# Performance work log

Measured on AMD Instinct MI355X. Metric: run time of the kernel, lower is better.

Reference implementation:

```python
import math
import jax, jax.numpy as jnp
from jax import lax
import numpy as np

D_MODEL = 1024
BATCH = 8
SEQ = 2048
DEPTH = 1
DEC_BATCH = 128
DEC_SEQ = 1

RMS_EPS = 1e-6
SC_DIM = D_MODEL
SC_WIDTH = 3
SSM_D_INNER = 2 * D_MODEL
SSM_HEAD_DIM = 64
SSM_HEADS = SSM_D_INNER // SSM_HEAD_DIM
SSM_STATE = 128
SSM_GROUPS = 4
SSM_CONV = 4
SSM_CHUNK = 128
SSM_CONV_DIM = SSM_D_INNER + 2 * SSM_GROUPS * SSM_STATE
MEM_LEN = 256
ATTN_HEADS = 4
ATTN_HEAD_DIM = D_MODEL // ATTN_HEADS
ATTN_DIM = ATTN_HEADS * ATTN_HEAD_DIM
N_BRANCHES = 3
FFN_HIDDEN = ((8 * D_MODEL // 3 + 255) // 256) * 256
IN_SIZES = (SC_DIM, SC_DIM, SC_DIM, SSM_D_INNER, SSM_CONV_DIM, SSM_HEADS, ATTN_DIM, N_BRANCHES * D_MODEL)
IN_COLS = sum(IN_SIZES)


def rmsnorm(x, w, eps=RMS_EPS):
    xf = x.astype(jnp.float32)
    y = xf * lax.rsqrt(jnp.mean(xf * xf, axis=-1, keepdims=True) + eps)
    return (y * w.astype(jnp.float32)).astype(x.dtype)


def group_rmsnorm(x, w, groups, eps=RMS_EPS):
    xf = x.astype(jnp.float32)
    shp = xf.shape
    xg = xf.reshape(shp[:-1] + (groups, shp[-1] // groups))
    xg = xg * lax.rsqrt(jnp.mean(xg * xg, axis=-1, keepdims=True) + eps)
    return (xg.reshape(shp) * w.astype(jnp.float32)).astype(x.dtype)


def causal_depthwise_conv(u, hist, w):
    width = w.shape[0]
    seq = u.shape[1]
    full = jnp.concatenate([hist.astype(u.dtype), u], axis=1)
    out = full[:, 0:seq] * w[0]
    for k in range(1, width):
        out = out + full[:, k:k + seq] * w[k]
    return out, full[:, seq:]


def ssd_chunked(xs, dt, a, bm, cm, s0):
    bsz, seq, nh, hd = xs.shape
    ng, ns = bm.shape[2], bm.shape[3]
    hpg = nh // ng
    q = SSM_CHUNK
    nc = seq // q
    f32 = jnp.float32
    xdt = (xs.astype(f32) * dt[..., None]).reshape(bsz, nc, q, ng, hpg, hd)
    br = bm.astype(f32).reshape(bsz, nc, q, ng, ns)
    cr = cm.astype(f32).reshape(bsz, nc, q, ng, ns)
    acum = jnp.cumsum((dt * a).reshape(bsz, nc, q, ng, hpg), axis=2)
    causal = jnp.tril(jnp.ones((q, q), dtype=bool))[:, :, None, None]
    seg = acum[:, :, :, None] - acum[:, :, None, :]
    lmat = jnp.exp(jnp.where(causal, seg, -jnp.inf))
    cb = jnp.einsum('bcign,bcjgn->bcijg', cr, br)
    y_diag = jnp.einsum('bcijg,bcijgh,bcjghp->bcighp', cb, lmat, xdt)
    decay_states = jnp.exp(acum[:, :, -1:] - acum)
    chunk_states = jnp.einsum('bcjgn,bcjgh,bcjghp->bcghpn', br, decay_states, xdt)
    chunk_decay = jnp.exp(acum[:, :, -1])

    def carry_step(s, inp):
        st, dec = inp
        return s * dec[..., None, None] + st, s

    s_init = s0.astype(f32).reshape(bsz, ng, hpg, hd, ns)
    s_final, s_prev = lax.scan(carry_step, s_init,
                               (jnp.moveaxis(chunk_states, 1, 0), jnp.moveaxis(chunk_decay, 1, 0)))
    s_prev = jnp.moveaxis(s_prev, 0, 1)
    y_off = jnp.einsum('bcign,bcghpn,bcigh->bcighp', cr, s_prev, jnp.exp(acum))
    y = (y_diag + y_off).reshape(bsz, seq, nh, hd)
    return y.astype(xs.dtype), s_final.reshape(bsz, nh, hd, ns).astype(s0.dtype)


def ssd_recurrent(xs, dt, a, bm, cm, s0):
    hpg = xs.shape[2] // bm.shape[2]
    f32 = jnp.float32

    def step(s, inp):
        xt, dtt, bt, ct = inp
        bh = jnp.repeat(bt, hpg, axis=1)
        ch = jnp.repeat(ct, hpg, axis=1)
        s = s * jnp.exp(dtt * a)[..., None, None] + (dtt[..., None] * xt)[..., None] * bh[:, :, None, :]
        return s, jnp.einsum('bhpn,bhn->bhp', s, ch)

    seqs = (jnp.moveaxis(xs.astype(f32), 1, 0), jnp.moveaxis(dt.astype(f32), 1, 0),
            jnp.moveaxis(bm.astype(f32), 1, 0), jnp.moveaxis(cm.astype(f32), 1, 0))
    s_final, ys = lax.scan(step, s0.astype(f32), seqs)
    return jnp.moveaxis(ys, 0, 1).astype(xs.dtype), s_final.astype(s0.dtype)


def mixer_block(xn, mem_k, mem_v, sc_hist, ssm_hist, ssm_s0, ssd_fn,
                w_in, sc_conv_w, w_sc_out, ssm_conv_w, ssm_conv_b, ssm_dt_bias, ssm_a_log, ssm_d,
                ssm_norm_w, w_ssm_out, w_attn_o, w_merge_o):
    bsz, seq, _ = xn.shape
    splits = [int(v) for v in np.cumsum(IN_SIZES)[:-1]]
    sc_b, sc_c, sc_x, z, xbc, dt_raw, q, gates = jnp.split(xn @ w_in, splits, axis=-1)
    conv_u, sc_new = causal_depthwise_conv(sc_c * sc_x, sc_hist, sc_conv_w)
    y_a = (sc_b * conv_u) @ w_sc_out
    xbc_c, ssm_conv_new = causal_depthwise_conv(xbc, ssm_hist, ssm_conv_w)
    xbc_c = jax.nn.silu(xbc_c + ssm_conv_b)
    xs, bm, cm = jnp.split(xbc_c, [SSM_D_INNER, SSM_D_INNER + SSM_GROUPS * SSM_STATE], axis=-1)
    xs = xs.reshape(bsz, seq, SSM_HEADS, SSM_HEAD_DIM)
    bm = bm.reshape(bsz, seq, SSM_GROUPS, SSM_STATE)
    cm = cm.reshape(bsz, seq, SSM_GROUPS, SSM_STATE)
    dt = jax.nn.softplus(dt_raw.astype(jnp.float32) + ssm_dt_bias.astype(jnp.float32))
    a = -jnp.exp(ssm_a_log.astype(jnp.float32))
    y_ssd, ssm_new = ssd_fn(xs, dt, a, bm, cm, ssm_s0)
    y_ssd = (y_ssd + ssm_d[:, None] * xs).reshape(bsz, seq, SSM_D_INNER) * jax.nn.silu(z)
    y_b = group_rmsnorm(y_ssd, ssm_norm_w, SSM_GROUPS) @ w_ssm_out
    qh = q.reshape(bsz, seq, ATTN_HEADS, ATTN_HEAD_DIM)
    scores = jnp.einsum('blhd,bmhd->bhlm', qh, mem_k).astype(jnp.float32) * (ATTN_HEAD_DIM ** -0.5)
    probs = jax.nn.softmax(scores, axis=-1).astype(mem_v.dtype)
    y_c = jnp.einsum('bhlm,bmhd->blhd', probs, mem_v).reshape(bsz, seq, ATTN_DIM) @ w_attn_o
    g_a, g_b, g_c = jnp.split(jax.nn.sigmoid(gates), N_BRANCHES, axis=-1)
    merged = g_a * y_a + g_b * y_b + g_c * y_c
    return merged @ w_merge_o, (sc_new, ssm_conv_new, ssm_new)


def swiglu(xn, w_gate, w_up, w_down):
    return (jax.nn.silu(xn @ w_gate) * (xn @ w_up)) @ w_down


def setup_inputs(seed: int = 0) -> dict:
    key = jax.random.key(seed)
    ks = jax.random.split(key, 32)
    f32 = jnp.float32

    def nrm(k, shape, scale):
        return jax.random.normal(k, shape, f32) * scale

    dt0 = jnp.exp(jax.random.uniform(ks[13], (DEPTH, SSM_HEADS), f32) * (math.log(0.1) - math.log(0.001)) + math.log(0.001))
    return {
        'x_prompt': nrm(ks[0], (BATCH, SEQ, D_MODEL), 1.0),
        'x_sample': nrm(ks[1], (DEC_BATCH, DEC_SEQ, D_MODEL), 1.0),
        'mem_prompt': nrm(ks[2], (BATCH, MEM_LEN, D_MODEL), 1.0),
        'cache_mem_k': nrm(ks[3], (DEPTH, DEC_BATCH, MEM_LEN, ATTN_HEADS, ATTN_HEAD_DIM), 1.0),
        'cache_mem_v': nrm(ks[4], (DEPTH, DEC_BATCH, MEM_LEN, ATTN_HEADS, ATTN_HEAD_DIM), 1.0),
        'state_conv': nrm(ks[5], (DEPTH, DEC_BATCH, SC_WIDTH - 1, SC_DIM), 1.0),
        'state_ssm_conv': nrm(ks[6], (DEPTH, DEC_BATCH, SSM_CONV - 1, SSM_CONV_DIM), 1.0),
        'state_ssm': nrm(ks[7], (DEPTH, DEC_BATCH, SSM_HEADS, SSM_HEAD_DIM, SSM_STATE), 0.2),
        'norm_mix_w': 1.0 + nrm(ks[8], (DEPTH, D_MODEL), 0.02),
        'w_in': nrm(ks[9], (DEPTH, D_MODEL, IN_COLS), D_MODEL ** -0.5),
        'sc_conv_w': nrm(ks[10], (DEPTH, SC_WIDTH, SC_DIM), SC_WIDTH ** -0.5),
        'w_sc_out': nrm(ks[11], (DEPTH, SC_DIM, D_MODEL), SC_DIM ** -0.5),
        'ssm_conv_w': nrm(ks[12], (DEPTH, SSM_CONV, SSM_CONV_DIM), SSM_CONV ** -0.5),
        'ssm_conv_b': nrm(ks[14], (DEPTH, SSM_CONV_DIM), 0.02),
        'ssm_dt_bias': dt0 + jnp.log(-jnp.expm1(-dt0)),
        'ssm_a_log': jnp.log(jax.random.uniform(ks[15], (DEPTH, SSM_HEADS), f32, 1.0, 16.0)),
        'ssm_d': 1.0 + nrm(ks[16], (DEPTH, SSM_HEADS), 0.1),
        'ssm_norm_w': 1.0 + nrm(ks[17], (DEPTH, SSM_D_INNER), 0.02),
        'w_ssm_out': nrm(ks[18], (DEPTH, SSM_D_INNER, D_MODEL), SSM_D_INNER ** -0.5),
        'norm_mem_w': 1.0 + nrm(ks[19], (DEPTH, D_MODEL), 0.02),
        'w_mem_k': nrm(ks[20], (DEPTH, D_MODEL, ATTN_DIM), D_MODEL ** -0.5),
        'w_mem_v': nrm(ks[21], (DEPTH, D_MODEL, ATTN_DIM), D_MODEL ** -0.5),
        'w_attn_o': nrm(ks[22], (DEPTH, ATTN_DIM, D_MODEL), ATTN_DIM ** -0.5),
        'w_merge_o': nrm(ks[23], (DEPTH, D_MODEL, D_MODEL), D_MODEL ** -0.5),
        'norm_ffn_w': 1.0 + nrm(ks[24], (DEPTH, D_MODEL), 0.02),
        'w_ffn_gate': nrm(ks[25], (DEPTH, D_MODEL, FFN_HIDDEN), D_MODEL ** -0.5),
        'w_ffn_up': nrm(ks[26], (DEPTH, D_MODEL, FFN_HIDDEN), D_MODEL ** -0.5),
        'w_ffn_down': nrm(ks[27], (DEPTH, FFN_HIDDEN, D_MODEL), FFN_HIDDEN ** -0.5),
        'norm_final_w': 1.0 + nrm(ks[28], (D_MODEL,), 0.02),
    }


def reference(x_prompt, x_sample, mem_prompt, cache_mem_k, cache_mem_v, state_conv, state_ssm_conv, state_ssm,
              norm_mix_w, w_in, sc_conv_w, w_sc_out, ssm_conv_w, ssm_conv_b, ssm_dt_bias, ssm_a_log, ssm_d,
              ssm_norm_w, w_ssm_out, norm_mem_w, w_mem_k, w_mem_v, w_attn_o, w_merge_o,
              norm_ffn_w, w_ffn_gate, w_ffn_up, w_ffn_down, norm_final_w):
    xp = x_prompt
    xs = x_sample
    bp = xp.shape[0]
    p_mk, p_mv, p_conv, p_ssmc, p_ssm = [], [], [], [], []
    s_conv, s_ssmc, s_ssm = [], [], []
    for l in range(DEPTH):
        layer_w = (w_in[l], sc_conv_w[l], w_sc_out[l], ssm_conv_w[l], ssm_conv_b[l], ssm_dt_bias[l], ssm_a_log[l],
                   ssm_d[l], ssm_norm_w[l], w_ssm_out[l], w_attn_o[l], w_merge_o[l])
        mem_n = rmsnorm(mem_prompt, norm_mem_w[l])
        mk = (mem_n @ w_mem_k[l]).reshape(bp, MEM_LEN, ATTN_HEADS, ATTN_HEAD_DIM)
        mv = (mem_n @ w_mem_v[l]).reshape(bp, MEM_LEN, ATTN_HEADS, ATTN_HEAD_DIM)
        h, (sc_p, ssmc_p, ssm_p) = mixer_block(
            rmsnorm(xp, norm_mix_w[l]), mk, mv,
            jnp.zeros((bp, SC_WIDTH - 1, SC_DIM), xp.dtype),
            jnp.zeros((bp, SSM_CONV - 1, SSM_CONV_DIM), xp.dtype),
            jnp.zeros((bp, SSM_HEADS, SSM_HEAD_DIM, SSM_STATE), xp.dtype),
            ssd_chunked, *layer_w)
        xp = xp + h
        xp = xp + swiglu(rmsnorm(xp, norm_ffn_w[l]), w_ffn_gate[l], w_ffn_up[l], w_ffn_down[l])
        p_mk.append(mk)
        p_mv.append(mv)
        p_conv.append(sc_p)
        p_ssmc.append(ssmc_p)
        p_ssm.append(ssm_p)
        h, (sc_s, ssmc_s, ssm_s) = mixer_block(
            rmsnorm(xs, norm_mix_w[l]), cache_mem_k[l], cache_mem_v[l],
            state_conv[l], state_ssm_conv[l], state_ssm[l],
            ssd_recurrent, *layer_w)
        xs = xs + h
        xs = xs + swiglu(rmsnorm(xs, norm_ffn_w[l]), w_ffn_gate[l], w_ffn_up[l], w_ffn_down[l])
        s_conv.append(sc_s)
# ... rest of the reference not shown
```

## Files before the change

kernel.hip:

```cpp
#ifndef HOST_EMU
#include <hip/hip_runtime.h>
#include <cstdio>
#include <cstdint>
#define DEV __device__ __forceinline__
#define DEVM __device__ __forceinline__
#define LAS __attribute__((address_space(3)))
#define GAS __attribute__((address_space(1)))
#endif

#ifndef CFG_BATCH
#define CFG_BATCH 8
#endif
#ifndef CFG_SEQ
#define CFG_SEQ 2048
#endif
#ifndef CFG_DEC
#define CFG_DEC 128
#endif
constexpr int D = 1024, BATCH = CFG_BATCH, SEQ = CFG_SEQ, DEC = CFG_DEC;
constexpr int MP = BATCH * SEQ;
constexpr int M_ALL = MP + 256;
constexpr int MT_ALL = M_ALL / 256, MT_P = MP / 256;
constexpr int MEM = 256, HEADS = 4, HD = 256;
constexpr int NCH = SEQ / 128;
// ... 81 lines not shown
#endif

DEV unsigned f2bf(float f) { unsigned u = __builtin_bit_cast(unsigned, f); return (u + 0x7fffu + ((u >> 16) & 1u)) >> 16; }
DEV unsigned pk2(float lo, float hi) { return cvt_pk_bf16(lo, hi); }
DEV float bflo(unsigned w) { return __builtin_bit_cast(float, w << 16); }
DEV float bfhi(unsigned w) { return __builtin_bit_cast(float, w & 0xffff0000u); }
DEV float bf1(bf16_t b) { return __builtin_bit_cast(float, (unsigned)b << 16); }
DEV float sigmoidf_(float x) { return fast_rcp(1.0f + fast_exp(-x)); }
DEV float siluf_(float x) { return x * fast_rcp(1.0f + fast_exp(-x)); }
DEV float softplusf_(float x) { return x > 20.f ? x : log1pf(expf(x)); }
DEV float wave_sum(float v) {
#pragma unroll
    for (int o = 1; o < 64; o <<= 1) v += SHFL_XOR(v, o);
    return v;
}
DEV u32x4 pack8(const f32x4& a, const f32x4& b) { u32x4 w; w.x = cvt_pk_bf16(a[0], a[1]); w.y = cvt_pk_bf16(a[2], a[3]); w.z = cvt_pk_bf16(b[0], b[1]); w.w = cvt_pk_bf16(b[2], b[3]); return w; }
DEV void unpack8(const u32x4& w, float (&o)[8]) { o[0] = bflo(w.x); o[1] = bfhi(w.x); o[2] = bflo(w.y); o[3] = bfhi(w.y); o[4] = bflo(w.z); o[5] = bfhi(w.z); o[6] = bflo(w.w); o[7] = bfhi(w.w); }

struct Params {
    const float* in[29];
    float* out;
    unsigned char* ws;
    int ph_lo, ph_hi, dup_ph, dup_sub;
};
enum { I_XP = 0, I_XS, I_MEM, I_CK, I_CV, I_SCONV, I_SSMCONV, I_SSM, I_NMIX, I_WIN, I_SCW, I_WSC, I_SSMCW, I_SSMCB, I_DTB, I_ALOG, I_SSMD, I_SSMNW, I_WSSM,
       I_NMEM, I_WMK, I_WMV, I_WAO, I_WMO, I_NFFN, I_WG, I_WU, I_WDN, I_NFIN };

namespace pg8 {
constexpr int BM = 256, BK = 64, HALF = 128, HTB = HALF * BK * 2, STAGE_BYTES = 8 * HTB, NXCD = 8, WGM = 8;
DEV int lds_byte(int r, int c) { const int st = (r >> 4) * 2 + (c >> 5), rr = r & 15, cc = c & 31, ob = rr * 64 + cc * 2; return st * 1024 + (ob ^ (((ob >> 9) & 1) << 5)); }
// ... 89 lines not shown
using pg8::Unit;

struct Frame {
    LAS unsigned char* lds;
    unsigned char* ws;
    const Params* P;
    float* out;
    int tid, lane, wave, G, bid;
    int dry, sub;
};
#define WSP(T, off) ((T*)(F.ws + (off)))

DEV void transpose_item(const float* W, int src_pitch, int k0, int n0, bf16_t* WT, size_t dst_pitch, int dst_row0, int dst_k, const float* kscale, LAS float* scr, int lane) {
    float v[32];
#pragma unroll
    for (int i = 0; i < 32; ++i) { const int kk = 2 * i + (lane >> 5); v[i] = W[(size_t)(k0 + kk) * src_pitch + n0 + (lane & 31)]; }
#pragma unroll
    for (int i = 0; i < 32; ++i) { const int kk = 2 * i + (lane >> 5); float x = v[i]; if (kscale) x *= kscale[k0 + kk]; scr[kk * 33 + (lane & 31)] = x; }
    WAVE_LDS_SYNC();
    const int c = lane & 7;
#pragma unroll
    for (int j = 0; j < 4; ++j) { const int n = (lane >> 3) + 8 * j; const LAS float* s = scr + (8 * c) * 33 + n;
        u32x4 o; o.x = pk2(s[0 * 33], s[1 * 33]); o.y = pk2(s[2 * 33], s[3 * 33]); o.z = pk2(s[4 * 33], s[5 * 33]); o.w = pk2(s[6 * 33], s[7 * 33]);
        *(u32x4*)(WT + (size_t)(dst_row0 + n) * dst_pitch + dst_k + 8 * c) = o; }
    WAVE_LDS_SYNC();
}
DEV int win_dst_row(int c) {
    if (c < 1024) return c;
    if (c < 2048) { const int j = (c - 1024) >> 7; return 1024 + 256 * j + ((c - 1024) & 127); }
    if (c < 3072) { const int j = (c - 2048) >> 7; return 1024 + 256 * j + 128 + ((c - 2048) & 127); }
    if (c < 8192) return c;
// ... 125 lines not shown
};
struct SchedP5 {
    const char* ACAT; const char* WCAT; int G, c;
    DEVM bool next(int i, Unit& u) const {
        const int su = i / 3, seg = i - 3 * su; const long L = (long)su * G + c;
        if (L >= MT_P * 4) return false;
        pg8::tile_of((int)L, MT_P, 4, u.pm, u.pn); u.kind = seg; u.nt = seg == 1 ? 32 : 16;
        const size_t koff = (seg == 0 ? 0 : (seg == 1 ? 1024 : 3072)) * 2;
        u.A = ACAT + (size_t)u.pm * 256 * 4096 * 2 + koff; u.B = WCAT + (size_t)u.pn * 256 * 4096 * 2 + koff; return true;
    }
};
struct EpiP5 {
    unsigned char* ws;
    DEVM void operator()(const f32x4 (&acc)[2][2][4][2], const Unit& u, int wr, int wc, int fr, int fq) const {
        const int row0 = u.pm * 256 + wr * 64 + fr, col0 = u.pn * 256 + wc * 32 + 8 * fq, seg = u.kind;
        const bf16_t* Gt = (const bf16_t*)(ws + WS_G) + seg * 1024; float* SC = (float*)(ws + WS_MSCR); bf16_t* MG = (bf16_t*)(ws + WS_MERGED);
#pragma unroll
        for (int ai = 0; ai < 2; ++ai)
#pragma unroll
            for (int m = 0; m < 4; ++m) { const size_t row = (size_t)(row0 + ai * 128 + m * 16);
#pragma unroll
                for (int bj = 0; bj < 2; ++bj) { const int col = col0 + bj * 128; float g[8]; unpack8(*(const u32x4*)(Gt + row * 3072 + col), g);
                    f32x4 v0 = acc[ai][bj][m][0], v1 = acc[ai][bj][m][1];
#pragma unroll
                    for (int e = 0; e < 4; ++e) { v0[e] *= g[e]; v1[e] *= g[4 + e]; }
                    float* sp = SC + row * 1024 + col;
                    if (seg > 0) { v0 += *(const f32x4*)sp; v1 += *(const f32x4*)(sp + 4); }
                    if (seg < 2) { *(f32x4*)sp = v0; *(f32x4*)(sp + 4) = v1; }
                    else *(u32x4*)(MG + row * 1024 + col) = pack8(v0, v1); } }
    }
};
struct SchedPlain {
    const char* A; const char* B; int nM, nN, nt, G, c; size_t pitchB;
    DEVM bool next(int i, Unit& u) const {
        const long L = (long)i * G + c; if (L >= nM * nN) return false;
        pg8::tile_of((int)L, nM, nN, u.pm, u.pn); u.kind = 0; u.nt = nt; u.A = A + (size_t)u.pm * 256 * pitchB; u.B = B + (size_t)u.pn * 256 * pitchB; return true;
    }
};
struct EpiP6 {
    unsigned char* ws; const float* xp; const float* xs;
    DEVM void operator()(const f32x4 (&acc)[2][2][4][2], const Unit& u, int wr, int wc, int fr, int fq) const {
        const int row0 = u.pm * 256 + wr * 64 + fr, col0 = u.pn * 256 + wc * 32 + 8 * fq;
        float* X2 = (float*)(ws + WS_XP2); bf16_t* X2B = (bf16_t*)(ws + WS_XP2B); float* SS = (float*)ws + CW_SS2;
#pragma unroll
        for (int ai = 0; ai < 2; ++ai)
#pragma unroll
            for (int m = 0; m < 4; ++m) { const int row = row0 + ai * 128 + m * 16; float s = 0.f;
                const float* xr = row < MP ? xp + (size_t)row * D : (row < MP + DEC ? xs + (size_t)(row - MP) * D : nullptr);
#pragma unroll
                for (int bj = 0; bj < 2; ++bj) { const int col = col0 + bj * 128; f32x4 v0 = acc[ai][bj][m][0], v1 = acc[ai][bj][m][1];
                    if (xr) { v0 += *(const f32x4*)(xr + col); v1 += *(const f32x4*)(xr + col + 4); }
                    s += (v0[0] * v0[0] + v0[1] * v0[1]) + (v0[2] * v0[2] + v0[3] * v0[3]) + (v1[0] * v1[0] + v1[1] * v1[1]) + (v1[2] * v1[2] + v1[3] * v1[3]);
                    float* o = X2 + (size_t)row * 1024 + col; *(f32x4*)o = v0; *(f32x4*)(o + 4) = v1;
                    *(u32x4*)(X2B + (size_t)row * 1024 + col) = pack8(v0, v1); }
                s += SHFL_XOR(s, 16); s += SHFL_XOR(s, 32);
                if (fq == 0) ATOMIC_ADD_F32(SS + row, s); }
    }
};
struct EpiP7 {
    unsigned char* ws;
    DEVM void operator()(const f32x4 (&acc)[2][2][4][2], const Unit& u, int wr, int wc, int fr, int fq) const {
        const int row0 = u.pm * 256 + wr * 64 + fr, col0 = u.pn * 128 + wc * 32 + 8 * fq;
        const float* SS2 = (const float*)ws + CW_SS2; bf16_t* H = (bf16_t*)(ws + WS_HID);
#pragma unroll
        for (int ai = 0; ai < 2; ++ai)
#pragma unroll
            for (int m = 0; m < 4; ++m) { const int row = row0 + ai * 128 + m * 16; const float rs = fast_rsqrt(SS2[row] * (1.f / 1024.f) + EPS);
                f32x4 h0, h1;
#pragma unroll
                for (int e = 0; e < 4; ++e) { h0[e] = siluf_(rs * acc[ai][0][m][0][e]) * (rs * acc[ai][1][m][0][e]); h1[e] = siluf_(rs * acc[ai][0][m][1][e]) * (rs * acc[ai][1][m][1][e]); }
                *(u32x4*)(H + (size_t)row * FF + col0) = pack8(h0, h1); }
    }
};
struct EpiP8 {
    unsigned char* ws; float* out;
    DEVM void operator()(const f32x4 (&acc)[2][2][4][2], const Unit& u, int wr, int wc, int fr, int fq) const {
        const int row0 = u.pm * 256 + wr * 64 + fr, col0 = u.pn * 256 + wc * 32 + 8 * fq;
        const float* X2 = (const float*)(ws + WS_XP2); float* SS = (float*)ws + CW_SS3;
#pragma unroll
        for (int ai = 0; ai < 2; ++ai)
#pragma unroll
            for (int m = 0; m < 4; ++m) { const int row = row0 + ai * 128 + m * 16; float s = 0.f;
                float* orow = row < MP + DEC ? out + O_YP + (size_t)row * D : (float*)(ws + WS_DUMP) + (size_t)(row - MP) * D;
#pragma unroll
                for (int bj = 0; bj < 2; ++bj) { const int col = col0 + bj * 128; const float* x = X2 + (size_t)row * 1024 + col;
                    const f32x4 v0 = acc[ai][bj][m][0] + *(const f32x4*)x, v1 = acc[ai][bj][m][1] + *(const f32x4*)(x + 4);
                    s += (v0[0] * v0[0] + v0[1] * v0[1]) + (v0[2] * v0[2] + v0[3] * v0[3]) + (v1[0] * v1[0] + v1[1] * v1[1]) + (v1[2] * v1[2] + v1[3] * v1[3]);
                    *(f32x4*)(orow + col) = v0; *(f32x4*)(orow + col + 4) = v1; }
                s += SHFL_XOR(s, 16); s += SHFL_XOR(s, 32);
                if (fq == 0) ATOMIC_ADD_F32(SS + row, s); }
    }
};


template <bool AF32, bool SUMSQ>
DEV void skinny_core(Frame& F, const void* A_, size_t lda, const bf16_t* B, size_t ldb, int K, f32x4 (&acc)[2][2], float& ssq) {
    const int tid = F.tid, w = F.wave, l15 = F.lane & 15, lq = F.lane >> 4;
    LAS bf16_t* BL = (LAS bf16_t*)F.lds;
    const bf16_t* ap = (const bf16_t*)A_ + (size_t)(16 * w + l15) * lda + 8 * lq;
    const float* apf = (const float*)A_ + (size_t)(16 * w + l15) * lda + 8 * lq;
    const int r0 = tid >> 5, ch = tid & 31;
    u32x4 st[4];
#pragma unroll
    for (int hf = 0; hf < 2; ++hf)
#pragma unroll
        for (int nf = 0; nf < 2; ++nf) acc[hf][nf] = (f32x4){0.f, 0.f, 0.f, 0.f};
    BLOCK_SYNC();
#pragma unroll
// ... 42 lines not shown
        else if (pn < 32) { bf16_t* o = WSP(bf16_t, WS_XBC) + (size_t)row * XBCW + (pn - 20) * 256 + cb; *(u32x2*)o = pack4(v0); *(u32x2*)(o + 128) = pack4(v1); }
        else if (pn < 48) {
#pragma unroll
            for (int e = 0; e < 4; ++e) { v0[e] = sigmoidf_(v0[e]); v1[e] = sigmoidf_(v1[e]); }
            bf16_t* o = WSP(bf16_t, WS_G) + (size_t)row * 3072 + (pn - 36) * 256 + cb; *(u32x2*)o = pack4(v0); *(u32x2*)(o + 128) = pack4(v1); }
        else if (cg == 0) { const f32x4 b = *(const f32x4*)(F.P->in[I_DTB] + cb); f32x4 d;
#pragma unroll
            for (int e = 0; e < 4; ++e) d[e] = softplusf_(v0[e] + b[e]);
            *(f32x4*)(WSP(float, WS_DT) + (size_t)row * 32 + cb) = d; } }
}
DEV void sk_merge_item(Frame& F, int item) {
    const int pc = item >> 3, kc = item & 7, pn = pc >> 2, cg = pc & 3, w = F.wave, l15 = F.lane & 15, lq = F.lane >> 4, s = 16 * w + l15, row = MP + s;
    const int seg = kc < 2 ? 0 : (kc < 6 ? 1 : 2), koff = 512 * kc;
    f32x4 acc[2][2]; float dummy = 0.f;
    skinny_core<false, false>(F, WSP(const bf16_t, WS_ACAT) + (size_t)MP * 4096 + koff, 4096, WSP(const bf16_t, WS_WCAT) + (size_t)(pn * 256 + 32 * cg) * 4096 + koff, 4096, 512, acc, dummy);
    if (s < DEC) { float* SM = (float*)F.ws + CW_SM + (size_t)s * 1024;
#pragma unroll
        for (int hf = 0; hf < 2; ++hf)
#pragma unroll
            for (int nf = 0; nf < 2; ++nf) { const int col = pn * 256 + 128 * hf + 32 * cg + 16 * nf + 4 * lq; const u32x2 g = *(const u32x2*)(WSP(const bf16_t, WS_G) + (size_t)row * 3072 + seg * 1024 + col);
                ATOMIC_ADD_F32(SM + col, bflo(g.x) * acc[hf][nf][0]); ATOMIC_ADD_F32(SM + col + 1, bfhi(g.x) * acc[hf][nf][1]);
                ATOMIC_ADD_F32(SM + col + 2, bflo(g.y) * acc[hf][nf][2]); ATOMIC_ADD_F32(SM + col + 3, bfhi(g.y) * acc[hf][nf][3]); } }
}
DEV void sk_mergeo_item(Frame& F, int item) {
    const int pc = item >> 2, kc = item & 3, pn = pc >> 2, cg = pc & 3, w = F.wave, l15 = F.lane & 15, lq = F.lane >> 4, s = 16 * w + l15;
    f32x4 acc[2][2]; float dummy = 0.f;
    skinny_core<true, false>(F, (const float*)F.ws + CW_SM + 256 * kc, 1024, WSP(const bf16_t, WS_WMO) + (size_t)(pn * 256 + 32 * cg) * 1024 + 256 * kc, 1024, 256, acc, dummy);
    if (s < DEC) { float* X = WSP(float, WS_XP2) + (size_t)(MP + s) * 1024;
#pragma unroll
        for (int hf = 0; hf < 2; ++hf)
#pragma unroll
            for (int nf = 0; nf < 2; ++nf) { const int col = pn * 256 + 128 * hf + 32 * cg + 16 * nf + 4 * lq;
#pragma unroll
                for (int e = 0; e < 4; ++e) ATOMIC_ADD_F32(X + col + e, acc[hf][nf][e]); } }
}
DEV void sk_up_item(Frame& F, int item) {
    const int pn = item >> 2, cg = item & 3, w = F.wave, l15 = F.lane & 15, lq = F.lane >> 4, row = MP + 16 * w + l15;
    f32x4 acc[2][2]; float ssq = 0.f;
    skinny_core<true, true>(F, WSP(const float, WS_XP2) + (size_t)MP * 1024, 1024, WSP(const bf16_t, WS_WGU) + (size_t)(pn * 256 + 32 * cg) * 1024, 1024, 1024, acc, ssq);
    ssq += SHFL_XOR(ssq, 16); ssq += SHFL_XOR(ssq, 32);
    const float rs = fast_rsqrt(ssq * (1.f / 1024.f) + EPS);
#pragma unroll
    for (int nf = 0; nf < 2; ++nf) { f32x4 h;
#pragma unroll
        for (int e = 0; e < 4; ++e) h[e] = siluf_(rs * acc[0][nf][e]) * (rs * acc[1][nf][e]);
        *(u32x2*)(WSP(bf16_t, WS_HID) + (size_t)row * FF + pn * 128 + 32 * cg + 16 * nf + 4 * lq) = pack4(h); }
}
DEV void sk_down_item(Frame& F, int item) {
    const int pc = item / 11, kc = item - 11 * pc, pn = pc >> 2, cg = pc & 3, w = F.wave, l15 = F.lane & 15, lq = F.lane >> 4, s = 16 * w + l15;
    f32x4 acc[2][2]; float dummy = 0.f;
    skinny_core<false, false>(F, WSP(const bf16_t, WS_HID) + (size_t)MP * FF + 256 * kc, FF, WSP(const bf16_t, WS_WD) + (size_t)(pn * 256 + 32 * cg) * FF + 256 * kc, FF, 256, acc, dummy);
    if (s < DEC) { float* O = F.out + O_YS + (size_t)s * D;
#pragma unroll
        for (int hf = 0; hf < 2; ++hf)
#pragma unroll
            for (int nf = 0; nf < 2; ++nf) { const int col = pn * 256 + 128 * hf + 32 * cg + 16 * nf + 4 * lq;
#pragma unroll
                for (int e = 0; e < 4; ++e) ATOMIC_ADD_F32(O + col + e, acc[hf][nf][e]); } }
}
DEV void copy_sample_rows(Frame& F, const float* src, float* dst) {
    for (int i = F.bid * 512 + F.tid; i < DEC * 256; i += F.G * 512) ((f32x4*)dst)[i] = ((const f32x4*)src)[i];
}

DEV void conv8(const bf16_t* XBC, int rowbase, int t, int col, const float* cw, const float* cbias, float (&o)[8]) {
    const f32x4 b0 = *(const f32x4*)(cbias + col), b1 = *(const f32x4*)(cbias + col + 4);
    float a[8] = {b0[0], b0[1], b0[2], b0[3], b1[0], b1[1], b1[2], b1[3]};
#pragma unroll
// ... 177 lines not shown
DEV void s_ssmconv_state_item(Frame& F, int s) {
    const bf16_t* XBC = WSP(const bf16_t, WS_XBC) + (size_t)(MP + s) * XBCW; const float* hist = F.P->in[I_SSMCONV] + (size_t)s * 3 * XBCW; float* o = F.out + O_SSSMC + (size_t)s * 3 * XBCW;
    for (int i = F.tid; i < XBCW; i += 512) { o[i] = hist[XBCW + i]; o[XBCW + i] = hist[2 * XBCW + i]; o[2 * XBCW + i] = bf1(XBC[i]); }
}
DEV void s_ssd_item(Frame& F, int item) {
    const int g = item & 3, s = item >> 2, tid = F.tid, row = MP + s;
    LAS float* xc = (LAS float*)F.lds;
    LAS float* yb = xc + 768;
    LAS float* red = yb + 512;
    const bf16_t* XBC = WSP(const bf16_t, WS_XBC) + (size_t)row * XBCW; const float* hist = F.P->in[I_SSMCONV] + (size_t)s * 3 * XBCW;
    const float* cw = F.P->in[I_SSMCW]; const float* cbias = F.P->in[I_SSMCB];
    const int n4 = (tid & 31) * 4, pb = tid >> 5;
    const float* s0 = F.P->in[I_SSM] + ((size_t)s * 32 + 8 * g) * 8192 + pb * 128 + n4; float* s1 = F.out + O_SSSM + ((size_t)s * 32 + 8 * g) * 8192 + pb * 128 + n4;
    f32x4 so[4];
#pragma unroll
    for (int k = 0; k < 4; ++k) so[k] = *(const f32x4*)(s0 + 16 * k * 128);
    BLOCK_SYNC();
    for (int i = tid; i < 768; i += 512) { const int col = i < 512 ? g * 512 + i : (i < 640 ? DIN + g * 128 + (i - 512) : DIN + 512 + g * 128 + (i - 640));
        const float v = cbias[col] + cw[col] * hist[col] + cw[XBCW + col] * hist[XBCW + col] + cw[2 * XBCW + col] * hist[2 * XBCW + col] + cw[3 * XBCW + col] * bf1(XBC[col]);
        xc[i] = siluf_(v); }
    BLOCK_SYNC();
    const f32x4 Bv = *(const LAS f32x4*)(xc + 512 + n4), Cv = *(const LAS f32x4*)(xc + 640 + n4);
    const bf16_t* Z = WSP(const bf16_t, WS_ACAT) + (size_t)row * 4096 + 1024;
#pragma unroll 1
    for (int hq = 0; hq < 8; ++hq) { const int h = 8 * g + hq; const float dt = WSP(const float, WS_DT)[(size_t)row * 32 + h];
        const float dA = expf(dt * (-expf(F.P->in[I_ALOG][h]))), Dh = F.P->in[I_SSMD][h];
        f32x4 sn_[4];
#pragma unroll
        for (int k = 0; k < 4; ++k) sn_[k] = so[k];
        if (hq < 7) {
#pragma unroll
            for (int k = 0; k < 4; ++k) so[k] = *(const f32x4*)(s0 + (size_t)(hq + 1) * 8192 + 16 * k * 128); }
#pragma unroll
        for (int k = 0; k < 4; ++k) { const int p = pb + 16 * k; const float xv = xc[hq * 64 + p], dx = dt * xv; f32x4 sn;
#pragma unroll
            for (int e = 0; e < 4; ++e) sn[e] = sn_[k][e] * dA + dx * Bv[e];
            *(f32x4*)(s1 + (size_t)hq * 8192 + 16 * k * 128) = sn;
            float y = (sn[0] * Cv[0] + sn[1] * Cv[1]) + (sn[2] * Cv[2] + sn[3] * Cv[3]);
            y += SHFL_XOR(y, 1); y += SHFL_XOR(y, 2); y += SHFL_XOR(y, 4); y += SHFL_XOR(y, 8); y += SHFL_XOR(y, 16);
            if ((tid & 31) == 0) { y += Dh * xv; yb[hq * 64 + p] = y * siluf_(bf1(Z[h * 64 + p])); } } }
    BLOCK_SYNC();
    const float yv = yb[tid]; const float ssw = wave_sum(yv * yv);
    if (F.lane == 0) red[F.wave] = ssw;
    BLOCK_SYNC();
    float tot = 0.f;
#pragma unroll
    for (int i = 0; i < 8; ++i) tot += red[i];
    const float rs = fast_rsqrt(tot * (1.f / 512.f) + EPS);
    if (!F.dry) WSP(bf16_t, WS_ACAT)[(size_t)row * 4096 + 1024 + g * 512 + tid] = (bf16_t)f2bf(yv * rs * F.P->in[I_SSMNW][g * 512 + tid]);
}
DEV void s_attn_item(Frame& F, int item) {
    const int h = item & 3, s = item >> 2, tid = F.tid, lane = F.lane, w = F.wave, row = MP + s;
    LAS float* sc = (LAS float*)F.lds;
    LAS float* part = sc + 256;
    bf16_t* QO = WSP(bf16_t, WS_ACAT) + (size_t)row * 4096 + 3072 + h * HD;
    const float* Kc = F.P->in[I_CK] + ((size_t)s * MEM * HEADS + h) * HD + 4 * lane; const float* Vc = F.P->in[I_CV] + ((size_t)s * MEM * HEADS + h) * HD + 4 * lane;
    BLOCK_SYNC();
    const u32x2 qw = *(const u32x2*)(QO + 4 * lane); const float q0 = bflo(qw.x), q1 = bfhi(qw.x), q2 = bflo(qw.y), q3 = bfhi(qw.y);
#pragma unroll 1
    for (int i0 = 0; i0 < 32; i0 += 8) { f32x4 kv[8];
#pragma unroll
        for (int u = 0; u < 8; ++u) kv[u] = *(const f32x4*)(Kc + (size_t)(32 * w + i0 + u) * (HEADS * HD));
#pragma unroll
        for (int u = 0; u < 8; ++u) { const float d = wave_sum((kv[u][0] * q0 + kv[u][1] * q1) + (kv[u][2] * q2 + kv[u][3] * q3)); if (lane == 0) sc[32 * w + i0 + u] = d * 0.0625f; } }
    BLOCK_SYNC();
    if (w == 0) { const f32x4 v = *(const LAS f32x4*)(sc + 4 * lane); float mx = fmaxf(fmaxf(v[0], v[1]), fmaxf(v[2], v[3]));
#pragma unroll
        for (int o = 1; o < 64; o <<= 1) mx = fmaxf(mx, SHFL_XOR(mx, o));
        f32x4 p; float sm = 0.f;
#pragma unroll
        for (int e = 0; e < 4; ++e) { p[e] = expf(v[e] - mx); sm += p[e]; }
        sm = wave_sum(sm); const float inv = 1.f / sm;
        *(LAS f32x4*)(sc + 4 * lane) = p * inv; }
    BLOCK_SYNC();
    f32x4 acc = (f32x4){0.f, 0.f, 0.f, 0.f};
#pragma unroll 1
    for (int i0 = 0; i0 < 32; i0 += 8) { f32x4 vv[8];
#pragma unroll
        for (int u = 0; u < 8; ++u) vv[u] = *(const f32x4*)(Vc + (size_t)(32 * w + i0 + u) * (HEADS * HD));
#pragma unroll
        for (int u = 0; u < 8; ++u) acc += vv[u] * sc[32 * w + i0 + u]; }
    *(LAS f32x4*)(part + w * 256 + 4 * lane) = acc;
    BLOCK_SYNC();
    if (tid < 256 && !F.dry) { float o = 0.f;
#pragma unroll
        for (int k = 0; k < 8; ++k) o += part[k * 256 + tid];
        QO[tid] = (bf16_t)f2bf(o); }
}

DEV void p3_scan(Frame& F) {
    bf16_t* CH = WSP(bf16_t, WS_CHST); const float* CDEC = WSP(const float, WS_CDEC);
    const int ntask = BATCH * 32 * 64 * 32;
    for (int i = F.bid * 512 + F.tid; i < ntask; i += F.G * 512) {
        const int n4 = (i & 31) * 4, p = (i >> 5) & 63, h = (i >> 11) & 31, b = i >> 16;
// ... 87 lines not shown
            u32x2 o; o.x = pk2(bflo(k.x) * rs * wv[0], bfhi(k.x) * rs * wv[1]); o.y = pk2(bflo(k.y) * rs * wv[2], bfhi(k.y) * rs * wv[3]);
            if (!F.dry) *(u32x2*)(Zrow + g * 512 + cidx) = o; }
}

DEV void p9_final(Frame& F) {
    const int gw = F.bid * 8 + F.wave, NGW = F.G * 8, lane = F.lane; const float* SS3 = (const float*)F.ws + CW_SS3; const f32x4* wv = (const f32x4*)F.P->in[I_NFIN] + lane;
    for (int m = gw; m < MP + DEC; m += NGW) { f32x4* x = (f32x4*)(F.out + O_YP + (size_t)m * D) + lane; f32x4 v[4]; float rs;
#pragma unroll
        for (int j = 0; j < 4; ++j) v[j] = x[64 * j];
        if (m < MP) rs = fast_rsqrt(SS3[m] * (1.f / 1024.f) + EPS);
        else { float s = 0.f;
#pragma unroll
            for (int j = 0; j < 4; ++j) s += (v[j][0] * v[j][0] + v[j][1] * v[j][1]) + (v[j][2] * v[j][2] + v[j][3] * v[j][3]);
            rs = fast_rsqrt(wave_sum(s) * (1.f / 1024.f) + EPS); }
#pragma unroll
        for (int j = 0; j < 4; ++j) { const f32x4 ww = wv[64 * j]; f32x4 o = v[j] * rs; o = o * ww; x[64 * j] = o; } }
}

constexpr int N_PHASES = 10;
#ifndef PH_MASK
#define PH_MASK 0x3ff
#endif
#define PH_ON(k) ((PH_MASK >> (k)) & 1)
DEV void run_phase(const Frame& F0, int ph) {
    if (!((PH_MASK >> ph) & 1)) return;
    Frame F = F0;
    OPAQUE_V(F.tid); OPAQUE_S(F.bid); OPAQUE_S(F.G);
    F.lane = F.tid & 63; F.wave = RFL(F.tid >> 6);
    const int G = F.G, bid = F.bid;
    if (ph == 0) { p0_prep(F); }
    else if (ph == 1) {
// ... 17 lines not shown
            if (F.sub & 32) pstate_item(Fi, r); }
    } else if (ph == 3) { p3_scan(F); }
    else if (ph == 4) {
        constexpr int N_OUT = BATCH * NCH * 4, TOT = N_OUT + DEC * 4;
        const int nk = bid < TOT ? (TOT - 1 - bid) / G + 1 : 0;
        for (int k = 0; k < nk; ++k) { const int r = bid + ((bid & 1) ? nk - 1 - k : k) * G; Frame Fi = F; OPAQUE_V(Fi.tid); Fi.lane = Fi.tid & 63;
            if (r < N_OUT) { if (F.sub & 1) ssd_out_item(Fi, r); } else { if (F.sub & 8) s_ssd_item(Fi, r - N_OUT); } }
    }
    else if (ph == 5) {
        SchedP5 S{(const char*)(F.ws + WS_ACAT), (const char*)(F.ws + WS_WCAT), G, bid}; EpiP5 E{F.ws};
        copy_sample_rows(F, F.P->in[I_XS], WSP(float, WS_XP2) + (size_t)MP * 1024);
        for (int it = bid; it < 128; it += G) sk_merge_item(F, it);
        BLOCK_SYNC();
        pg8::gemm_phase(F.lds, 4096, S, E);
    } else if (ph == 6) {
        SchedPlain S{(const char*)(F.ws + WS_MERGED), (const char*)(F.ws + WS_WMO), MT_P, 4, 16, G, bid, (size_t)1024 * 2}; EpiP6 E{F.ws, F.P->in[I_XP], F.P->in[I_XS]};
        for (int it = bid; it < 64; it += G) sk_mergeo_item(F, it);
        BLOCK_SYNC();
        pg8::gemm_phase(F.lds, 1024, S, E);
    } else if (ph == 7) {
        SchedPlain S{(const char*)(F.ws + WS_XP2B), (const char*)(F.ws + WS_WGU), MT_P, GU_TILES, 16, G, bid, (size_t)1024 * 2}; EpiP7 E{F.ws};
        copy_sample_rows(F, WSP(const float, WS_XP2) + (size_t)MP * 1024, F.out + O_YS);
        { const int hb = G / 2; if (bid >= hb) for (int it = bid - hb; it < GU_TILES * 4; it += G - hb) sk_up_item(F, it); }
        BLOCK_SYNC();
        pg8::gemm_phase(F.lds, 1024, S, E);
    } else if (ph == 8) {
        SchedPlain S{(const char*)(F.ws + WS_HID), (const char*)(F.ws + WS_WD), MT_P, 4, FF / 64, G, bid, (size_t)FF * 2}; EpiP8 E{F.ws, F.out};
        for (int it = bid; it < 176; it += G) sk_down_item(F, it);
        BLOCK_SYNC();
        pg8::gemm_phase(F.lds, FF, S, E);
    } else if (ph == 9) { p9_final(F); }
}

#ifndef HOST_EMU
#define XB_TMO      128
#define XB_XCNT(j)  (256  + 64 * (j))
#define XB_XSUB(j)  (1280 + 64 * (j))
#define XB_XGEN(j)  (2304 + 64 * (j))
#define XB_TOP      3328
#define XB_TOPGEN   3392
#define XCD_BAR_WORDS 3456
#define XB_SPIN_CAP (1u << 18)
// ... 103 lines not shown
```

Measured before the change: 1.473 ms.

## Shrink epilogue traffic with bf16 scratch and residual, prefetching, nontemporal access

The merge-GEMM epilogue now keeps its running partial sums in bf16 instead of fp32. The residual stream after the mixer is stored only as bf16, and the FFN-down epilogue reads that bf16 copy instead of a separate fp32 buffer. The P5, P6 and P8 epilogues double-buffer their gate, scratch and residual loads one row-step ahead. Nontemporal loads and stores are used for streaming data: weight transposes, SSM state, memory K/V and the final norm output. A dry flag also suppresses atomics and stores in dry runs. The goal is less HBM traffic and more hidden latency in the epilogues, at the cost of bf16 rounding in the partial sums and the residual.

```diff
diff --git a/kernel.hip b/kernel.hip
--- a/kernel.hip
+++ b/kernel.hip
@@ -119,6 +119,11 @@
     for (int o = 1; o < 64; o <<= 1) v += SHFL_XOR(v, o);
     return v;
 }
+#ifndef HOST_EMU
+DEV f32x4 ld_nt(const float* p) { return __builtin_nontemporal_load((const f32x4*)p); }
+DEV float ld_nt1(const float* p) { return __builtin_nontemporal_load(p); }
+DEV void st_nt_f(void* p, const f32x4& v) { __builtin_nontemporal_store(v, (f32x4*)p); }
+#endif
 DEV u32x4 pack8(const f32x4& a, const f32x4& b) { u32x4 w; w.x = cvt_pk_bf16(a[0], a[1]); w.y = cvt_pk_bf16(a[2], a[3]); w.z = cvt_pk_bf16(b[0], b[1]); w.w = cvt_pk_bf16(b[2], b[3]); return w; }
 DEV void unpack8(const u32x4& w, float (&o)[8]) { o[0] = bflo(w.x); o[1] = bfhi(w.x); o[2] = bflo(w.y); o[3] = bfhi(w.y); o[4] = bflo(w.z); o[5] = bfhi(w.z); o[6] = bflo(w.w); o[7] = bfhi(w.w); }
 
@@ -238,7 +243,7 @@
 DEV void transpose_item(const float* W, int src_pitch, int k0, int n0, bf16_t* WT, size_t dst_pitch, int dst_row0, int dst_k, const float* kscale, LAS float* scr, int lane) {
     float v[32];
 #pragma unroll
-    for (int i = 0; i < 32; ++i) { const int kk = 2 * i + (lane >> 5); v[i] = W[(size_t)(k0 + kk) * src_pitch + n0 + (lane & 31)]; }
+    for (int i = 0; i < 32; ++i) { const int kk = 2 * i + (lane >> 5); v[i] = ld_nt1(W + (size_t)(k0 + kk) * src_pitch + n0 + (lane & 31)); }
 #pragma unroll
     for (int i = 0; i < 32; ++i) { const int kk = 2 * i + (lane >> 5); float x = v[i]; if (kscale) x *= kscale[k0 + kk]; scr[kk * 33 + (lane & 31)] = x; }
     WAVE_LDS_SYNC();
@@ -394,20 +399,25 @@
     unsigned char* ws;
     DEVM void operator()(const f32x4 (&acc)[2][2][4][2], const Unit& u, int wr, int wc, int fr, int fq) const {
         const int row0 = u.pm * 256 + wr * 64 + fr, col0 = u.pn * 256 + wc * 32 + 8 * fq, seg = u.kind;
-        const bf16_t* Gt = (const bf16_t*)(ws + WS_G) + seg * 1024; float* SC = (float*)(ws + WS_MSCR); bf16_t* MG = (bf16_t*)(ws + WS_MERGED);
-#pragma unroll
-        for (int ai = 0; ai < 2; ++ai)
-#pragma unroll
-            for (int m = 0; m < 4; ++m) { const size_t row = (size_t)(row0 + ai * 128 + m * 16);
-#pragma unroll
-                for (int bj = 0; bj < 2; ++bj) { const int col = col0 + bj * 128; float g[8]; unpack8(*(const u32x4*)(Gt + row * 3072 + col), g);
-                    f32x4 v0 = acc[ai][bj][m][0], v1 = acc[ai][bj][m][1];
-#pragma unroll
-                    for (int e = 0; e < 4; ++e) { v0[e] *= g[e]; v1[e] *= g[4 + e]; }
-                    float* sp = SC + row * 1024 + col;
-                    if (seg > 0) { v0 += *(const f32x4*)sp; v1 += *(const f32x4*)(sp + 4); }
-                    if (seg < 2) { *(f32x4*)sp = v0; *(f32x4*)(sp + 4) = v1; }
-                    else *(u32x4*)(MG + row * 1024 + col) = pack8(v0, v1); } }
+        const bf16_t* Gt = (const bf16_t*)(ws + WS_G) + seg * 1024 + col0; bf16_t* SC = (bf16_t*)(ws + WS_MSCR) + col0; bf16_t* MG = (bf16_t*)(ws + WS_MERGED) + col0;
+        u32x4 gq[2][2], sq[2][2];
+#define P5_LOAD(st_, buf_) do { const size_t row_ = (size_t)(row0 + ((st_) >> 2) * 128 + ((st_) & 3) * 16); \
+            gq[buf_][0] = *(const u32x4*)(Gt + row_ * 3072); gq[buf_][1] = *(const u32x4*)(Gt + row_ * 3072 + 128); \
+            if (seg > 0) { sq[buf_][0] = *(const u32x4*)(SC + row_ * 1024); sq[buf_][1] = *(const u32x4*)(SC + row_ * 1024 + 128); } } while (0)
+        P5_LOAD(0, 0);
+#pragma unroll
+        for (int st = 0; st < 8; ++st) { const int ai = st >> 2, m = st & 3, cb_ = st & 1; const size_t row = (size_t)(row0 + ai * 128 + m * 16);
+            if (st < 7) P5_LOAD(st + 1, cb_ ^ 1);
+#pragma unroll
+            for (int bj = 0; bj < 2; ++bj) { float g[8]; unpack8(gq[cb_][bj], g);
+                f32x4 v0 = acc[ai][bj][m][0], v1 = acc[ai][bj][m][1];
+#pragma unroll
+                for (int e = 0; e < 4; ++e) { v0[e] *= g[e]; v1[e] *= g[4 + e]; }
+                if (seg > 0) { float p[8]; unpack8(sq[cb_][bj], p);
+#pragma unroll
+                    for (int e = 0; e < 4; ++e) { v0[e] += p[e]; v1[e] += p[4 + e]; } }
+                *(u32x4*)((seg < 2 ? SC : MG) + row * 1024 + bj * 128) = pack8(v0, v1); } }
+#undef P5_LOAD
     }
 };
 struct SchedPlain {
@@ -418,23 +428,25 @@
     }
 };
 struct EpiP6 {
-    unsigned char* ws; const float* xp; const float* xs;
+    unsigned char* ws; const float* xp; const float* xs; int dry;
     DEVM void operator()(const f32x4 (&acc)[2][2][4][2], const Unit& u, int wr, int wc, int fr, int fq) const {
         const int row0 = u.pm * 256 + wr * 64 + fr, col0 = u.pn * 256 + wc * 32 + 8 * fq;
-        float* X2 = (float*)(ws + WS_XP2); bf16_t* X2B = (bf16_t*)(ws + WS_XP2B); float* SS = (float*)ws + CW_SS2;
-#pragma unroll
-        for (int ai = 0; ai < 2; ++ai)
-#pragma unroll
-            for (int m = 0; m < 4; ++m) { const int row = row0 + ai * 128 + m * 16; float s = 0.f;
-                const float* xr = row < MP ? xp + (size_t)row * D : (row < MP + DEC ? xs + (size_t)(row - MP) * D : nullptr);
-#pragma unroll
-                for (int bj = 0; bj < 2; ++bj) { const int col = col0 + bj * 128; f32x4 v0 = acc[ai][bj][m][0], v1 = acc[ai][bj][m][1];
-                    if (xr) { v0 += *(const f32x4*)(xr + col); v1 += *(const f32x4*)(xr + col + 4); }
-                    s += (v0[0] * v0[0] + v0[1] * v0[1]) + (v0[2] * v0[2] + v0[3] * v0[3]) + (v1[0] * v1[0] + v1[1] * v1[1]) + (v1[2] * v1[2] + v1[3] * v1[3]);
-                    float* o = X2 + (size_t)row * 1024 + col; *(f32x4*)o = v0; *(f32x4*)(o + 4) = v1;
-                    *(u32x4*)(X2B + (size_t)row * 1024 + col) = pack8(v0, v1); }
-                s += SHFL_XOR(s, 16); s += SHFL_XOR(s, 32);
-                if (fq == 0) ATOMIC_ADD_F32(SS + row, s); }
+        bf16_t* X2B = (bf16_t*)(ws + WS_XP2B) + col0; float* SS = (float*)ws + CW_SS2; const float* xb = xp + col0;
+        f32x4 xq[2][4];
+#define P6_LOAD(st_, buf_) do { const float* xr_ = xb + (size_t)(row0 + ((st_) >> 2) * 128 + ((st_) & 3) * 16) * D; \
+            xq[buf_][0] = *(const f32x4*)xr_; xq[buf_][1] = *(const f32x4*)(xr_ + 4); xq[buf_][2] = *(const f32x4*)(xr_ + 128); xq[buf_][3] = *(const f32x4*)(xr_ + 132); } while (0)
+        P6_LOAD(0, 0);
+#pragma unroll
+        for (int st = 0; st < 8; ++st) { const int ai = st >> 2, m = st & 3, cb_ = st & 1, row = row0 + ai * 128 + m * 16; float sacc = 0.f;
+            if (st < 7) P6_LOAD(st + 1, cb_ ^ 1);
+#pragma unroll
+            for (int bj = 0; bj < 2; ++bj) { const f32x4 v0 = acc[ai][bj][m][0] + xq[cb_][2 * bj], v1 = acc[ai][bj][m][1] + xq[cb_][2 * bj + 1];
+                sacc += (v0[0] * v0[0] + v0[1] * v0[1]) + (v0[2] * v0[2] + v0[3] * v0[3]) + (v1[0] * v1[0] + v1[1] * v1[1]) + (v1[2] * v1[2] + v1[3] * v1[3]);
+                *(u32x4*)(X2B + (size_t)row * 1024 + bj * 128) = pack8(v0, v1); }
+            sacc += SHFL_XOR(sacc, 16); sacc += SHFL_XOR(sacc, 32);
+            if (fq == 0 && !dry) ATOMIC_ADD_F32(SS + row, sacc); }
+#undef P6_LOAD
+        (void)xs;
     }
 };
 struct EpiP7 {
@@ -442,36 +454,40 @@
     DEVM void operator()(const f32x4 (&acc)[2][2][4][2], const Unit& u, int wr, int wc, int fr, int fq) const {
         const int row0 = u.pm * 256 + wr * 64 + fr, col0 = u.pn * 128 + wc * 32 + 8 * fq;
         const float* SS2 = (const float*)ws + CW_SS2; bf16_t* H = (bf16_t*)(ws + WS_HID);
-#pragma unroll
-        for (int ai = 0; ai < 2; ++ai)
-#pragma unroll
-            for (int m = 0; m < 4; ++m) { const int row = row0 + ai * 128 + m * 16; const float rs = fast_rsqrt(SS2[row] * (1.f / 1024.f) + EPS);
-                f32x4 h0, h1;
-#pragma unroll
-                for (int e = 0; e < 4; ++e) { h0[e] = siluf_(rs * acc[ai][0][m][0][e]) * (rs * acc[ai][1][m][0][e]); h1[e] = siluf_(rs * acc[ai][0][m][1][e]) * (rs * acc[ai][1][m][1][e]); }
-                *(u32x4*)(H + (size_t)row * FF + col0) = pack8(h0, h1); }
+        float rsv[8];
+#pragma unroll
+        for (int st = 0; st < 8; ++st) rsv[st] = SS2[row0 + (st >> 2) * 128 + (st & 3) * 16];
+#pragma unroll
+        for (int st = 0; st < 8; ++st) { const int ai = st >> 2, m = st & 3, row = row0 + ai * 128 + m * 16; const float rs = fast_rsqrt(rsv[st] * (1.f / 1024.f) + EPS);
+            f32x4 h0, h1;
+#pragma unroll
+            for (int e = 0; e < 4; ++e) { h0[e] = siluf_(rs * acc[ai][0][m][0][e]) * (rs * acc[ai][1][m][0][e]); h1[e] = siluf_(rs * acc[ai][0][m][1][e]) * (rs * acc[ai][1][m][1][e]); }
+            *(u32x4*)(H + (size_t)row * FF + col0) = pack8(h0, h1); }
     }
 };
 struct EpiP8 {
-    unsigned char* ws; float* out;
+    unsigned char* ws; float* out; int dry;
     DEVM void operator()(const f32x4 (&acc)[2][2][4][2], const Unit& u, int wr, int wc, int fr, int fq) const {
         const int row0 = u.pm * 256 + wr * 64 + fr, col0 = u.pn * 256 + wc * 32 + 8 * fq;
-        const float* X2 = (const float*)(ws + WS_XP2); float* SS = (float*)ws + CW_SS3;
-#pragma unroll
-        for (int ai = 0; ai < 2; ++ai)
-#pragma unroll
-            for (int m = 0; m < 4; ++m) { const int row = row0 + ai * 128 + m * 16; float s = 0.f;
-                float* orow = row < MP + DEC ? out + O_YP + (size_t)row * D : (float*)(ws + WS_DUMP) + (size_t)(row - MP) * D;
-#pragma unroll
-                for (int bj = 0; bj < 2; ++bj) { const int col = col0 + bj * 128; const float* x = X2 + (size_t)row * 1024 + col;
-                    const f32x4 v0 = acc[ai][bj][m][0] + *(const f32x4*)x, v1 = acc[ai][bj][m][1] + *(const f32x4*)(x + 4);
-                    s += (v0[0] * v0[0] + v0[1] * v0[1]) + (v0[2] * v0[2] + v0[3] * v0[3]) + (v1[0] * v1[0] + v1[1] * v1[1]) + (v1[2] * v1[2] + v1[3] * v1[3]);
-                    *(f32x4*)(orow + col) = v0; *(f32x4*)(orow + col + 4) = v1; }
-                s += SHFL_XOR(s, 16); s += SHFL_XOR(s, 32);
-                if (fq == 0) ATOMIC_ADD_F32(SS + row, s); }
+        const bf16_t* X2 = (const bf16_t*)(ws + WS_XP2B) + col0; float* SS = (float*)ws + CW_SS3; float* ob = out + O_YP + col0;
+        u32x4 xq[2][2];
+#define P8_LOAD(st_, buf_) do { const bf16_t* xr_ = X2 + (size_t)(row0 + ((st_) >> 2) * 128 + ((st_) & 3) * 16) * 1024; \
+            xq[buf_][0] = *(const u32x4*)xr_; xq[buf_][1] = *(const u32x4*)(xr_ + 128); } while (0)
+        P8_LOAD(0, 0);
+#pragma unroll
+        for (int st = 0; st < 8; ++st) { const int ai = st >> 2, m = st & 3, cb_ = st & 1, row = row0 + ai * 128 + m * 16; float sacc = 0.f;
+            if (st < 7) P8_LOAD(st + 1, cb_ ^ 1);
+#pragma unroll
+            for (int bj = 0; bj < 2; ++bj) { float p[8]; unpack8(xq[cb_][bj], p); f32x4 v0 = acc[ai][bj][m][0], v1 = acc[ai][bj][m][1];
+#pragma unroll
+                for (int e = 0; e < 4; ++e) { v0[e] += p[e]; v1[e] += p[4 + e]; }
+                sacc += (v0[0] * v0[0] + v0[1] * v0[1]) + (v0[2] * v0[2] + v0[3] * v0[3]) + (v1[0] * v1[0] + v1[1] * v1[1]) + (v1[2] * v1[2] + v1[3] * v1[3]);
+                float* o = ob + (size_t)row * D + bj * 128; *(f32x4*)o = v0; *(f32x4*)(o + 4) = v1; }
+            sacc += SHFL_XOR(sacc, 16); sacc += SHFL_XOR(sacc, 32);
+            if (fq == 0 && !dry) ATOMIC_ADD_F32(SS + row, sacc); }
+#undef P8_LOAD
     }
 };
-
 
 template <bool AF32, bool SUMSQ>
 DEV void skinny_core(Frame& F, const void* A_, size_t lda, const bf16_t* B, size_t ldb, int K, f32x4 (&acc)[2][2], float& ssq) {
@@ -544,7 +560,7 @@
     const int seg = kc < 2 ? 0 : (kc < 6 ? 1 : 2), koff = 512 * kc;
     f32x4 acc[2][2]; float dummy = 0.f;
     skinny_core<false, false>(F, WSP(const bf16_t, WS_ACAT) + (size_t)MP * 4096 + koff, 4096, WSP(const bf16_t, WS_WCAT) + (size_t)(pn * 256 + 32 * cg) * 4096 + koff, 4096, 512, acc, dummy);
-    if (s < DEC) { float* SM = (float*)F.ws + CW_SM + (size_t)s * 1024;
+    if (s < DEC && !F.dry) { float* SM = (float*)F.ws + CW_SM + (size_t)s * 1024;
 #pragma unroll
         for (int hf = 0; hf < 2; ++hf)
 #pragma unroll
@@ -556,7 +572,7 @@
     const int pc = item >> 2, kc = item & 3, pn = pc >> 2, cg = pc & 3, w = F.wave, l15 = F.lane & 15, lq = F.lane >> 4, s = 16 * w + l15;
     f32x4 acc[2][2]; float dummy = 0.f;
     skinny_core<true, false>(F, (const float*)F.ws + CW_SM + 256 * kc, 1024, WSP(const bf16_t, WS_WMO) + (size_t)(pn * 256 + 32 * cg) * 1024 + 256 * kc, 1024, 256, acc, dummy);
-    if (s < DEC) { float* X = WSP(float, WS_XP2) + (size_t)(MP + s) * 1024;
+    if (s < DEC && !F.dry) { float* X = WSP(float, WS_XP2) + (size_t)(MP + s) * 1024;
 #pragma unroll
         for (int hf = 0; hf < 2; ++hf)
 #pragma unroll
@@ -580,7 +596,7 @@
     const int pc = item / 11, kc = item - 11 * pc, pn = pc >> 2, cg = pc & 3, w = F.wave, l15 = F.lane & 15, lq = F.lane >> 4, s = 16 * w + l15;
     f32x4 acc[2][2]; float dummy = 0.f;
     skinny_core<false, false>(F, WSP(const bf16_t, WS_HID) + (size_t)MP * FF + 256 * kc, FF, WSP(const bf16_t, WS_WD) + (size_t)(pn * 256 + 32 * cg) * FF + 256 * kc, FF, 256, acc, dummy);
-    if (s < DEC) { float* O = F.out + O_YS + (size_t)s * D;
+    if (s < DEC && !F.dry) { float* O = F.out + O_YS + (size_t)s * D;
 #pragma unroll
         for (int hf = 0; hf < 2; ++hf)
 #pragma unroll
@@ -788,7 +804,7 @@
     const float* s0 = F.P->in[I_SSM] + ((size_t)s * 32 + 8 * g) * 8192 + pb * 128 + n4; float* s1 = F.out + O_SSSM + ((size_t)s * 32 + 8 * g) * 8192 + pb * 128 + n4;
     f32x4 so[4];
 #pragma unroll
-    for (int k = 0; k < 4; ++k) so[k] = *(const f32x4*)(s0 + 16 * k * 128);
+    for (int k = 0; k < 4; ++k) so[k] = ld_nt(s0 + 16 * k * 128);
     BLOCK_SYNC();
     for (int i = tid; i < 768; i += 512) { const int col = i < 512 ? g * 512 + i : (i < 640 ? DIN + g * 128 + (i - 512) : DIN + 512 + g * 128 + (i - 640));
         const float v = cbias[col] + cw[col] * hist[col] + cw[XBCW + col] * hist[XBCW + col] + cw[2 * XBCW + col] * hist[2 * XBCW + col] + cw[3 * XBCW + col] * bf1(XBC[col]);
@@ -804,12 +820,12 @@
         for (int k = 0; k < 4; ++k) sn_[k] = so[k];
         if (hq < 7) {
 #pragma unroll
-            for (int k = 0; k < 4; ++k) so[k] = *(const f32x4*)(s0 + (size_t)(hq + 1) * 8192 + 16 * k * 128); }
+            for (int k = 0; k < 4; ++k) so[k] = ld_nt(s0 + (size_t)(hq + 1) * 8192 + 16 * k * 128); }
 #pragma unroll
         for (int k = 0; k < 4; ++k) { const int p = pb + 16 * k; const float xv = xc[hq * 64 + p], dx = dt * xv; f32x4 sn;
 #pragma unroll
             for (int e = 0; e < 4; ++e) sn[e] = sn_[k][e] * dA + dx * Bv[e];
-            *(f32x4*)(s1 + (size_t)hq * 8192 + 16 * k * 128) = sn;
+            st_nt_f(s1 + (size_t)hq * 8192 + 16 * k * 128, sn);
             float y = (sn[0] * Cv[0] + sn[1] * Cv[1]) + (sn[2] * Cv[2] + sn[3] * Cv[3]);
             y += SHFL_XOR(y, 1); y += SHFL_XOR(y, 2); y += SHFL_XOR(y, 4); y += SHFL_XOR(y, 8); y += SHFL_XOR(y, 16);
             if ((tid & 31) == 0) { y += Dh * xv; yb[hq * 64 + p] = y * siluf_(bf1(Z[h * 64 + p])); } } }
@@ -834,7 +850,7 @@
 #pragma unroll 1
     for (int i0 = 0; i0 < 32; i0 += 8) { f32x4 kv[8];
 #pragma unroll
-        for (int u = 0; u < 8; ++u) kv[u] = *(const f32x4*)(Kc + (size_t)(32 * w + i0 + u) * (HEADS * HD));
+        for (int u = 0; u < 8; ++u) kv[u] = ld_nt(Kc + (size_t)(32 * w + i0 + u) * (HEADS * HD));
 #pragma unroll
         for (int u = 0; u < 8; ++u) { const float d = wave_sum((kv[u][0] * q0 + kv[u][1] * q1) + (kv[u][2] * q2 + kv[u][3] * q3)); if (lane == 0) sc[32 * w + i0 + u] = d * 0.0625f; } }
     BLOCK_SYNC();
@@ -851,7 +867,7 @@
 #pragma unroll 1
     for (int i0 = 0; i0 < 32; i0 += 8) { f32x4 vv[8];
 #pragma unroll
-        for (int u = 0; u < 8; ++u) vv[u] = *(const f32x4*)(Vc + (size_t)(32 * w + i0 + u) * (HEADS * HD));
+        for (int u = 0; u < 8; ++u) vv[u] = ld_nt(Vc + (size_t)(32 * w + i0 + u) * (HEADS * HD));
 #pragma unroll
         for (int u = 0; u < 8; ++u) acc += vv[u] * sc[32 * w + i0 + u]; }
     *(LAS f32x4*)(part + w * 256 + 4 * lane) = acc;
@@ -969,7 +985,7 @@
             for (int j = 0; j < 4; ++j) s += (v[j][0] * v[j][0] + v[j][1] * v[j][1]) + (v[j][2] * v[j][2] + v[j][3] * v[j][3]);
             rs = fast_rsqrt(wave_sum(s) * (1.f / 1024.f) + EPS); }
 #pragma unroll
-        for (int j = 0; j < 4; ++j) { const f32x4 ww = wv[64 * j]; f32x4 o = v[j] * rs; o = o * ww; x[64 * j] = o; } }
+        for (int j = 0; j < 4; ++j) { const f32x4 ww = wv[64 * j]; f32x4 o = v[j] * rs; o = o * ww; st_nt_f(x + 64 * j, o); } }
 }
 
 constexpr int N_PHASES = 10;
@@ -1017,7 +1033,7 @@
         BLOCK_SYNC();
         pg8::gemm_phase(F.lds, 4096, S, E);
     } else if (ph == 6) {
-        SchedPlain S{(const char*)(F.ws + WS_MERGED), (const char*)(F.ws + WS_WMO), MT_P, 4, 16, G, bid, (size_t)1024 * 2}; EpiP6 E{F.ws, F.P->in[I_XP], F.P->in[I_XS]};
+        SchedPlain S{(const char*)(F.ws + WS_MERGED), (const char*)(F.ws + WS_WMO), MT_P, 4, 16, G, bid, (size_t)1024 * 2}; EpiP6 E{F.ws, F.P->in[I_XP], F.P->in[I_XS], F.dry};
         for (int it = bid; it < 64; it += G) sk_mergeo_item(F, it);
         BLOCK_SYNC();
         pg8::gemm_phase(F.lds, 1024, S, E);
@@ -1028,7 +1044,7 @@
         BLOCK_SYNC();
         pg8::gemm_phase(F.lds, 1024, S, E);
     } else if (ph == 8) {
-        SchedPlain S{(const char*)(F.ws + WS_HID), (const char*)(F.ws + WS_WD), MT_P, 4, FF / 64, G, bid, (size_t)FF * 2}; EpiP8 E{F.ws, F.out};
+        SchedPlain S{(const char*)(F.ws + WS_HID), (const char*)(F.ws + WS_WD), MT_P, 4, FF / 64, G, bid, (size_t)FF * 2}; EpiP8 E{F.ws, F.out, F.dry};
         for (int it = bid; it < 176; it += G) sk_down_item(F, it);
         BLOCK_SYNC();
         pg8::gemm_phase(F.lds, FF, S, E);
```

New measurement: 1.369 ms. -7.1%, faster.
